# Kernel tuning notes

Hardware: AMD Instinct MI355X
Metric: run time of the kernel (lower is better)

Reference implementation:

```python
"""One layer of a conditioned bidirectional hybrid encoder trunk (parallel head groups, Hymba-style).

Inputs:
  x       (BATCH, SEQ, D_MODEL)  residual stream
  c       (BATCH, D_MODEL)       per-sequence conditioning vector
  per-layer parameters stacked on a leading DEPTH axis, plus one T5 relative-bias table shared by all layers.
Output:
  (BATCH, SEQ, D_MODEL)

Layer:
  h   = RMSNorm(x) * (1 + scale1(c)) + shift1(c)
  one combined input projection -> columns partitioned into
      [NA q | NA k | NA v | DIFF q | DIFF k | DIFF v]
  group A: 2-D neighbourhood attention on the (ROWS x GRID_W) token grid with a learned 2-D relative bias
  group B: differential attention (softmax1 - lambda * softmax2) with T5 bucketed relative bias
  concat(groups) -> one output projection -> x += gate1(c) * out
  h2  = RMSNorm(x) * (1 + scale2(c)) + shift2(c);  x += gate2(c) * SwiGLU(h2)
Final RMSNorm.
"""
import math
import jax, jax.numpy as jnp
from jax import lax

D_MODEL = 2048
BATCH = 4
SEQ = 2048
DEPTH = 1

GRID_W = 64
HEAD_DIM = 128
MIX_WIDTH = D_MODEL
NA_WIDTH = MIX_WIDTH // 2
DA_WIDTH = MIX_WIDTH - NA_WIDTH
NA_HEADS = NA_WIDTH // HEAD_DIM
DA_HEADS = DA_WIDTH // HEAD_DIM
DA_QK_DIM = HEAD_DIM // 2
NA_WIN_ROWS_MAX = 8
NA_WIN_COLS = 16
T5_BUCKETS = 32
T5_MAX_DIST = 128
D_FF = -(-8 * D_MODEL // (3 * 256)) * 256
Q_BLOCK = 128
EPS = 1e-6
PROJ_WIDTH = 3 * NA_WIDTH + 2 * DA_HEADS * 2 * DA_QK_DIM + DA_WIDTH


def rms_norm(x, g):
    xf = x.astype(jnp.float32)
    y = xf * lax.rsqrt(jnp.mean(xf * xf, axis=-1, keepdims=True) + EPS)
    return (y * g.astype(jnp.float32)).astype(x.dtype)


def neighbourhood_attention(q, k, v, rpb):
    B, S, H, dh = q.shape
    rows = S // GRID_W
    kr = min(NA_WIN_ROWS_MAX, rows)
    kc = NA_WIN_COLS
    qg = q.reshape(B, rows, GRID_W, H, dh)
    kg = k.reshape(B, rows, GRID_W, H, dh)
    vg = v.reshape(B, rows, GRID_W, H, dh)
    r = jnp.arange(rows)
    row_start = jnp.clip(r - kr // 2, 0, rows - kr)
    key_rows = row_start[:, None] + jnp.arange(kr)[None, :]
    k_band = kg[:, key_rows]
    v_band = vg[:, key_rows]
    cidx = jnp.arange(GRID_W)
    col_start = jnp.clip(cidx - kc // 2, 0, GRID_W - kc)
    in_win = (cidx[None, :] >= col_start[:, None]) & (cidx[None, :] < col_start[:, None] + kc)
    rel_r = key_rows - r[:, None] + NA_WIN_ROWS_MAX - 1
    rel_c = jnp.clip(cidx[None, :] - cidx[:, None], -(kc - 1), kc - 1) + NA_WIN_COLS - 1
    bias = rpb.astype(jnp.float32)[:, rel_r[:, None, :, None], rel_c[None, :, None, :]]
    s = jnp.einsum('brqhd,brjkhd->bhrqjk', qg, k_band).astype(jnp.float32) * (dh ** -0.5)
    s = s + bias[None]
    s = jnp.where(in_win[:, None, :], s, -jnp.inf)
    p = jax.nn.softmax(s.reshape(B, H, rows, GRID_W, kr * GRID_W), axis=-1)
    p = p.reshape(B, H, rows, GRID_W, kr, GRID_W).astype(v.dtype)
    o = jnp.einsum('bhrqjk,brjkhd->brqhd', p, v_band)
    return o.reshape(B, S, H * dh)


def t5_bucket(rel):
    nb = T5_BUCKETS // 2
    ret = jnp.where(rel > 0, nb, 0)
    n = jnp.abs(rel)
    max_exact = nb // 2
    nf = jnp.maximum(n, 1).astype(jnp.float32)
    large = max_exact + (jnp.log(nf / max_exact) / math.log(T5_MAX_DIST / max_exact)
                         * (nb - max_exact)).astype(jnp.int32)
    large = jnp.minimum(large, nb - 1)
    return ret + jnp.where(n < max_exact, n, large)


def differential_attention(q, k, v, t5_table, lam):
    B, S, H, _, dq = q.shape
    nblk = S // Q_BLOCK
    kpos = jnp.arange(S)
    q_blocks = jnp.moveaxis(q.reshape(B, nblk, Q_BLOCK, H, 2, dq), 1, 0)
    starts = jnp.arange(nblk) * Q_BLOCK
    table = t5_table.astype(jnp.float32)
    scale = dq ** -0.5

    def block_fn(args):
        qb, start = args
        qpos = start + jnp.arange(Q_BLOCK)
        bias = jnp.transpose(table[t5_bucket(kpos[None, :] - qpos[:, None])], (2, 0, 1))
        s = jnp.einsum('bqhmd,bkhmd->bhmqk', qb, k).astype(jnp.float32) * scale
        s = s + bias[None, :, None]
        p = jax.nn.softmax(s, axis=-1)
        a = (p[:, :, 0] - lam * p[:, :, 1]).astype(v.dtype)
        return jnp.einsum('bhqk,bkhd->bqhd', a, v)

    o = lax.map(block_fn, (q_blocks, starts))
    return jnp.moveaxis(o, 0, 1).reshape(B, S, H, v.shape[-1])


def setup_inputs(seed: int = 0) -> dict:
    key = jax.random.key(seed)
    ks = jax.random.split(key, 20)
    f32 = jnp.float32
    D = D_MODEL
    nrm = lambda k, shape, s: jax.random.normal(k, shape, f32) * s
    return {
        "x": nrm(ks[0], (BATCH, SEQ, D), 1.0),
        "c": nrm(ks[1], (BATCH, D), 1.0),
        "w_ada": nrm(ks[2], (DEPTH, D, 6 * D), 0.5 * D ** -0.5),
        "b_ada": nrm(ks[3], (DEPTH, 6 * D), 0.01),
        "norm1_g": 1.0 + nrm(ks[4], (DEPTH, D), 0.02),
        "w_in": nrm(ks[5], (DEPTH, D, PROJ_WIDTH), D ** -0.5),
        "na_rpb": nrm(ks[6], (DEPTH, NA_HEADS, 2 * NA_WIN_ROWS_MAX - 1, 2 * NA_WIN_COLS - 1), 0.5),
        "na_out_g": 1.0 + nrm(ks[7], (DEPTH, NA_WIDTH), 0.02),
        "da_lambda": nrm(ks[8], (DEPTH, 4, DA_QK_DIM), 0.1),
        "da_subln_g": 1.0 + nrm(ks[9], (DEPTH, HEAD_DIM), 0.02),
        "t5_table": nrm(ks[10], (T5_BUCKETS, DA_HEADS), 0.5),
        "w_out": nrm(ks[11], (DEPTH, MIX_WIDTH, D), MIX_WIDTH ** -0.5),
        "norm2_g": 1.0 + nrm(ks[12], (DEPTH, D), 0.02),
        "w_gate": nrm(ks[13], (DEPTH, D, D_FF), D ** -0.5),
        "w_up": nrm(ks[14], (DEPTH, D, D_FF), D ** -0.5),
        "w_down": nrm(ks[15], (DEPTH, D_FF, D), D_FF ** -0.5),
        "final_g": 1.0 + nrm(ks[16], (D,), 0.02),
    }


def reference(x, c, w_ada, b_ada, norm1_g, w_in, na_rpb, na_out_g, da_lambda, da_subln_g,
              t5_table, w_out, norm2_g, w_gate, w_up, w_down, final_g):
    B, S, D = x.shape
    cs = jax.nn.silu(c)
    o1 = NA_WIDTH
    o2 = o1 + NA_WIDTH
    o3 = o2 + NA_WIDTH
    o4 = o3 + DA_HEADS * 2 * DA_QK_DIM
    o5 = o4 + DA_HEADS * 2 * DA_QK_DIM
    for layer in range(DEPTH):
        mod = cs @ w_ada[layer] + b_ada[layer]
        sh1, sc1, g1, sh2, sc2, g2 = jnp.split(mod, 6, axis=-1)

        h = rms_norm(x, norm1_g[layer]) * (1 + sc1[:, None]) + sh1[:, None]
        proj = h @ w_in[layer]
        na_q = proj[..., :o1].reshape(B, S, NA_HEADS, HEAD_DIM)
        na_k = proj[..., o1:o2].reshape(B, S, NA_HEADS, HEAD_DIM)
        na_v = proj[..., o2:o3].reshape(B, S, NA_HEADS, HEAD_DIM)
        da_q = proj[..., o3:o4].reshape(B, S, DA_HEADS, 2, DA_QK_DIM)
        da_k = proj[..., o4:o5].reshape(B, S, DA_HEADS, 2, DA_QK_DIM)
        da_v = proj[..., o5:].reshape(B, S, DA_HEADS, HEAD_DIM)

        na_o = rms_norm(neighbourhood_attention(na_q, na_k, na_v, na_rpb[layer]), na_out_g[layer])

        lam_init = 0.8 - 0.6 * math.exp(-0.3 * layer)
        lp = da_lambda[layer].astype(jnp.float32)
        lam = jnp.exp(jnp.sum(lp[0] * lp[1])) - jnp.exp(jnp.sum(lp[2] * lp[3])) + lam_init
        da_o = differential_attention(da_q, da_k, da_v, t5_table, lam)
        da_o = (rms_norm(da_o, da_subln_g[layer]) * (1.0 - lam_init)).reshape(B, S, DA_WIDTH)

        mix = jnp.concatenate([na_o, da_o], axis=-1) @ w_out[layer]
        x = x + g1[:, None] * mix

        h2 = rms_norm(x, norm2_g[layer]) * (1 + sc2[:, None]) + sh2[:, None]
        ff = (jax.nn.silu(h2 @ w_gate[layer]) * (h2 @ w_up[layer])) @ w_down[layer]
        x = x + g2[:, None] * ff
    return rms_norm(x, final_g)
```

## Files before the change

kernel.hip:

```cpp
#include <hip/hip_runtime.h>
#include <cstdio>
#include <cstdint>

typedef unsigned short bf16_t;
constexpr int BATCH = 4, SEQ = 2048, D = 2048, M = BATCH * SEQ;
constexpr int NH = 8, HD = 128, DQ = 64, PW = 6144, DFF = 5632;
constexpr int O_NAQ = 0, O_NAK = 1024, O_NAV = 2048, O_DAQ = 3072, O_DAK = 4096, O_DAV = 5120;
constexpr float EPS = 1e-6f;
constexpr float LOG2E = 1.4426950408889634f;
constexpr float C_NA = 0.08838834764831845f * LOG2E;
constexpr float C_DA = 0.125f * LOG2E;
constexpr float LAM_INIT = 0.2f;

constexpr size_t MiB = 1u << 20;
constexpr size_t WS_CTL = 0, CTL_BYTES = 1 * MiB;
constexpr int    CW_BAR = 4096;
constexpr size_t CTL_MOD = 128 * 1024;
constexpr size_t CTL_SSNA = 320 * 1024, CTL_SS1 = 352 * 1024, CTL_SS2 = 384 * 1024;
constexpr size_t WS_BGU = 1 * MiB;
constexpr size_t WS_WIN = 2 * MiB, WS_WOUT = 26 * MiB, WS_WGU = 34 * MiB, WS_WD = 78 * MiB;
constexpr size_t WS_H = 100 * MiB;
constexpr size_t WS_PROJ = 132 * MiB;
constexpr size_t WS_X1 = 228 * MiB;
constexpr size_t WS_A2 = 292 * MiB;
constexpr size_t WS_END = 324 * MiB;

__device__ __forceinline__ float bf2f(bf16_t v) { return __uint_as_float(((unsigned)v) << 16); }
__device__ __forceinline__ bf16_t f2bf(float f) { unsigned u = __float_as_uint(f); return (bf16_t)((u + 0x7fffu + ((u >> 16) & 1u)) >> 16); }
__device__ __forceinline__ unsigned pk2(float lo, float hi) { return (unsigned)f2bf(lo) | ((unsigned)f2bf(hi) << 16); }
__device__ __forceinline__ float silu_f(float v) { return v / (1.f + __expf(-v)); }
__device__ __forceinline__ float silu_fast(float v) { return v * __builtin_amdgcn_rcpf(1.f + __builtin_amdgcn_exp2f(-v * LOG2E)); }
__device__ __forceinline__ int t5_bucket(int rel) {
    const int n = rel < 0 ? -rel : rel; int b;
// ... 245 lines not shown
#undef PG8_SA
#undef PG8_SB
#undef PG8_STAGE
#undef PG8_LDA
#undef PG8_LDB
#undef PG8_MMA
#undef PG8_WAIT_V
#undef PG8_WAIT_L
#undef PG8_BAR
#undef PG8_SCHED
}
}

constexpr int NWAVES = 8;
constexpr int RING_OFF = 0, RING_BYTES = 131072;
constexpr int LDSCTL_OFF = RING_BYTES, MISC_OFF = LDSCTL_OFF + 320;
constexpr int LDS_BYTES = 147456;
#define GAS __attribute__((address_space(1)))
#define LAS __attribute__((address_space(3)))
typedef unsigned v4u __attribute__((ext_vector_type(4)));
typedef float f32x4 __attribute__((ext_vector_type(4)));
typedef short bf16x8 __attribute__((ext_vector_type(8)));
typedef GAS unsigned gu32;
#define RLX_AGENT __ATOMIC_RELAXED, __HIP_MEMORY_SCOPE_AGENT
#define LDS_WAIT() asm volatile("s_waitcnt lgkmcnt(0)" ::: "memory")
#define VM_WAIT() asm volatile("s_waitcnt vmcnt(0)" ::: "memory")

#define XB_TMO      128
#define XB_XCNT(j)  (256  + 64 * (j))
#define XB_XSUB(j)  (1280 + 64 * (j))
#define XB_XGEN(j)  (2304 + 64 * (j))
#define XB_TOP      3328
// ... 178 lines not shown

namespace att {
using bf16x8 = __attribute__((ext_vector_type(8))) short;
using s16x4  = __attribute__((ext_vector_type(4))) short;
using f32x16 = __attribute__((ext_vector_type(16))) float;
using u32x4  = __attribute__((ext_vector_type(4))) unsigned;
using f32x4  = __attribute__((ext_vector_type(4))) float;
#define ALAS __attribute__((address_space(3)))
#define SBAR() __builtin_amdgcn_sched_barrier(0)
constexpr int QBLK = 32, KVBLK = 64, NW = 8;
#ifndef ATT_SDEPTH
#define ATT_SDEPTH 1
#endif
constexpr float THR = 4.f;
constexpr int SHM_V = KVBLK * 128 * 2;
constexpr int L_V = 0, L_K = 2 * SHM_V, L_WS = L_K + 2 * 16384, L_LUT = L_WS + NW * 64 * 4, L_MISC = L_LUT + 4096, L_END = L_MISC + 256;
__device__ __forceinline__ int crow(int r, int hi) { return (r & 3) + 8 * (r >> 2) + 4 * hi; }
__device__ __forceinline__ unsigned cvtpk(float lo, float hi) { unsigned r; asm volatile("v_cvt_pk_bf16_f32 %0, %1, %2" : "=v"(r) : "v"(lo), "v"(hi)); return r; }
template <int DQK> __device__ __forceinline__ int kswz(int row, int colB) {
    if (DQK == 128) return row * 256 + (colB ^ ((row & 7) << 4));
    return row * 128 + (colB ^ (((row >> 1) & 7) << 4));
}
__device__ __forceinline__ int v_st(int k, int c) { const int kk = (k & ~0xC) | ((k & 4) << 1) | ((k & 8) >> 1); return ((kk >> 3) * 4 + (c >> 5)) * 512 + ((kk & 7) * 32 + (c & 31)) * 2; }
__device__ __forceinline__ int v_rd_base(int lane) { return ((lane & 3) << 3) | (((lane >> 2) & 3) << 6) | (((lane >> 4) & 1) << 5) | (((lane >> 5) & 1) << 8); }
constexpr int v_rd_off(int d0, int ks, int half) { return d0 * 512 + ks * 4096 + half * 2048; }
template <int OFF> __device__ __forceinline__ s16x4 tr_read(int vb) {
    s16x4 r; asm volatile("ds_read_b64_tr_b16 %0, %1 offset:%2" : "=&v"(r) : "v"(vb), "i"(OFF) : "memory"); return r;
}
template <int D0> __device__ __forceinline__ void pv_one(f32x16& od, int vb, bf16x8 pa0, bf16x8 pa1, bf16x8 pa2, bf16x8 pa3) {
    const s16x4 l0 = tr_read<v_rd_off(D0, 0, 0)>(vb), h0 = tr_read<v_rd_off(D0, 0, 1)>(vb), l1 = tr_read<v_rd_off(D0, 1, 0)>(vb), h1 = tr_read<v_rd_off(D0, 1, 1)>(vb);
    const s16x4 l2 = tr_read<v_rd_off(D0, 2, 0)>(vb), h2 = tr_read<v_rd_off(D0, 2, 1)>(vb), l3 = tr_read<v_rd_off(D0, 3, 0)>(vb), h3 = tr_read<v_rd_off(D0, 3, 1)>(vb);
// ... 30 lines not shown
    float ps = 0;
#pragma unroll
    for (int r = 0; r < 16; ++r) ps += p0[r];
#pragma unroll
    for (int r = 0; r < 16; ++r) ps += p1[r];
    { auto rr = __builtin_amdgcn_permlane32_swap(__float_as_uint(ps), __float_as_uint(ps), false, false);
      ps = __uint_as_float(rr[0]) + __uint_as_float(rr[1]); }
    l_reg = l_reg * alpha + ps;
#define PK4(P, BASE, OUT) do { unsigned a0 = cvtpk(P[BASE + 0], P[BASE + 1]), a1 = cvtpk(P[BASE + 2], P[BASE + 3]);   \
    unsigned b0 = cvtpk(P[BASE + 4], P[BASE + 5]), b1 = cvtpk(P[BASE + 6], P[BASE + 7]);                              \
    auto r0 = __builtin_amdgcn_permlane32_swap(a0, b0, false, false); auto r1 = __builtin_amdgcn_permlane32_swap(a1, b1, false, false); \
    u32x4 w = {r0[0], r1[0], r0[1], r1[1]}; OUT = *reinterpret_cast<bf16x8*>(&w); } while (0)
    PK4(p0, 0, pa0); PK4(p0, 8, pa1); PK4(p1, 0, pa2); PK4(p1, 8, pa3);
#undef PK4
}
template <int DQK> __device__ __forceinline__ void qkt(f32x16& p0, f32x16& p1, const ALAS char* Ks, const bf16x8* qr, int r32, int hi) {
#pragma unroll
    for (int d0 = 0; d0 < DQK / 16; ++d0) { const int cb = (d0 * 16 + hi * 8) * 2;
        const bf16x8 b0 = *reinterpret_cast<const ALAS bf16x8*>(Ks + kswz<DQK>(r32, cb));
        const bf16x8 b1 = *reinterpret_cast<const ALAS bf16x8*>(Ks + kswz<DQK>(32 + r32, cb));
        p0 = __builtin_amdgcn_mfma_f32_32x32x16_bf16(b0, qr[d0], p0, 0, 0, 0);
        p1 = __builtin_amdgcn_mfma_f32_32x32x16_bf16(b1, qr[d0], p1, 0, 0, 0); }
}

struct DaBias {
    const ALAS float* lut; float cneg, cpos; int q0w, lbase;
    __device__ __forceinline__ void init(int j, f32x16& p0, f32x16& p1) const {
        const int k0 = j * KVBLK, rel_min = k0 - q0w - 31, rel_max = k0 + 63 - q0w;
        if (rel_min >= 91) {
#pragma unroll
            for (int r = 0; r < 16; ++r) { p0[r] = cpos; p1[r] = cpos; }
        } else if (rel_max <= -91) {
#pragma unroll
            for (int r = 0; r < 16; ++r) { p0[r] = cneg; p1[r] = cneg; }
        } else {
            const ALAS float* lp = lut + (k0 + lbase);
#pragma unroll
            for (int r = 0; r < 16; ++r) { p0[r] = lp[crow(r, 0)]; p1[r] = lp[32 + crow(r, 0)]; }
        }
    }
};
struct NaBias {
    const ALAS float* tab; int bs, rw, rsw, lbase; unsigned mask0, mask1;
    __device__ __forceinline__ void init(int j, f32x16& p0, f32x16& p1) const {
        const int kr = bs + j; const float NEG = -INFINITY;
        if (kr < rsw || kr >= rsw + 8) {
#pragma unroll
            for (int r = 0; r < 16; ++r) { p0[r] = NEG; p1[r] = NEG; }
        } else {
            const ALAS float* lp = tab + ((kr - rw + 7) * 32 + lbase);
#pragma unroll
            for (int r = 0; r < 16; ++r) { const float a = lp[crow(r, 0)], b = lp[32 + crow(r, 0)];
                p0[r] = ((mask0 >> r) & 1u) ? a : NEG; p1[r] = ((mask1 >> r) & 1u) ? b : NEG; }
        }
    }
};

template <int DQK, class Bias, int SDEPTH>
__device__ __forceinline__ void attn_pass(const bf16_t* __restrict__ Qb, const bf16_t* __restrict__ Kh, const bf16_t* __restrict__ Vh, int NT, const Bias& B,
                                          ALAS char* lds, f32x16 (&o)[4], float& l_reg) {
    const int tid = threadIdx.x, wid = __builtin_amdgcn_readfirstlane(tid >> 6), lane = tid & 63, r32 = lane & 31, hi = lane >> 5;
    ALAS char* V_lds = lds + L_V; ALAS char* K_lds = lds + L_K; constexpr int SHM_K = KVBLK * DQK * 2;
    ALAS float* ws = (ALAS float*)(lds + L_WS) + wid * 64; ALAS float* al_l = ws + 32;
    float m_reg = -1e30f; l_reg = 0.f;
#pragma unroll
    for (int d = 0; d < 4; ++d)
#pragma unroll
        for (int r = 0; r < 16; ++r) o[d][r] = 0.f;
    bf16x8 qr[DQK / 16];
    { const char* Qt = (const char*)(Qb + (size_t)(wid * QBLK) * PW); const unsigned qo = (unsigned)((r32 * PW + hi * 8) * 2);
#pragma unroll
    for (int d0 = 0; d0 < DQK / 16; ++d0) qr[d0] = *reinterpret_cast<const bf16x8*>(Qt + qo + d0 * 32); }
    const int sr = tid >> 4, sc = (tid & 15) * 8, vst0 = v_st(sr, sc), vst1 = v_st(32 + sr, sc);
    const int ksr = DQK == 128 ? sr : (tid >> 3), ksc = DQK == 128 ? sc : (tid & 7) * 8;
    const int vb0 = (int)(uintptr_t)V_lds + v_rd_base(lane);
    const char* Vt = (const char*)Vh; const char* Kt = (const char*)Kh;
    const unsigned voV0 = (unsigned)((sr * PW + sc) * 2), voV1 = voV0 + 32u * PW * 2u, voK0 = (unsigned)((ksr * PW + ksc) * 2), voK1 = voK0 + 32u * PW * 2u;
    struct { bf16x8 vs0, vs1, ks0, ks1; } sr_[SDEPTH];
#define SLOAD(i, k0) do { const char* vt_ = Vt + (size_t)(k0) * (PW * 2); const char* kt_ = Kt + (size_t)(k0) * (PW * 2); \
    sr_[i].vs0 = *reinterpret_cast<const bf16x8*>(vt_ + voV0); sr_[i].vs1 = *reinterpret_cast<const bf16x8*>(vt_ + voV1); \
    sr_[i].ks0 = *reinterpret_cast<const bf16x8*>(kt_ + voK0); if (DQK == 128) sr_[i].ks1 = *reinterpret_cast<const bf16x8*>(kt_ + voK1); } while (0)
#define SWRITE(b, i) do { *(ALAS bf16x8*)(V_lds + (b) * SHM_V + vst0) = sr_[i].vs0; *(ALAS bf16x8*)(V_lds + (b) * SHM_V + vst1) = sr_[i].vs1; \
    *(ALAS bf16x8*)(K_lds + (b) * SHM_K + kswz<DQK>(ksr, ksc * 2)) = sr_[i].ks0; if (DQK == 128) *(ALAS bf16x8*)(K_lds + (b) * SHM_K + kswz<DQK>(32 + ksr, ksc * 2)) = sr_[i].ks1; } while (0)
#define SWAIT() do { if (SDEPTH == 1) asm volatile("s_waitcnt vmcnt(0)" ::: "memory"); else if (DQK == 128) asm volatile("s_waitcnt vmcnt(4)" ::: "memory"); else asm volatile("s_waitcnt vmcnt(3)" ::: "memory"); } while (0)
#define RESC(a) do { if (__any((a) < 1.f)) { if (hi == 0) al_l[r32] = (a); asm volatile("s_waitcnt lgkmcnt(0)" ::: "memory"); \
    _Pragma("unroll") for (int d = 0; d < 4; ++d) _Pragma("unroll") for (int r = 0; r < 16; ++r) o[d][r] *= al_l[crow(r, hi)]; } } while (0)
    f32x16 pA0, pA1, pB0, pB1; float alA, alB; bf16x8 pa0, pa1, pa2, pa3;
    constexpr int SE = 0, SO = SDEPTH - 1;
    SLOAD(SE, 0); asm volatile("s_waitcnt vmcnt(0)" ::: "memory"); SWRITE(0, SE); __syncthreads();
    B.init(0, pA0, pA1); qkt<DQK>(pA0, pA1, K_lds, qr, r32, hi); partialSM(pA0, pA1, m_reg, alA);
    SLOAD(SO, KVBLK); if (SDEPTH == 2) { if (2 < NT) SLOAD(SE, 2 * KVBLK); }
    SWAIT(); SWRITE(1, SO); __syncthreads();
    for (int j = 1; j + 1 < NT; j += 2) {
        SBAR(); B.init(j, pB0, pB1); qkt<DQK>(pB0, pB1, K_lds + SHM_K, qr, r32, hi);
        finishSM(pA0, pA1, alA, l_reg, pa0, pa1, pa2, pa3); SBAR();
        SLOAD(SO, (j + SDEPTH) * KVBLK); SBAR();
        pv_d0(o, vb0, pa0, pa1, pa2, pa3); partialSM(pB0, pB1, m_reg, alB);
        __syncthreads(); SWAIT(); SWRITE(0, SE);
        RESC(alB); __syncthreads();
        SBAR(); B.init(j + 1, pA0, pA1); qkt<DQK>(pA0, pA1, K_lds, qr, r32, hi);
        finishSM(pB0, pB1, alB, l_reg, pa0, pa1, pa2, pa3); SBAR();
        if (SDEPTH == 1 || j + 3 < NT) SLOAD(SE, (j + 1 + SDEPTH) * KVBLK); SBAR();
        pv_d0(o, vb0 + SHM_V, pa0, pa1, pa2, pa3); partialSM(pA0, pA1, m_reg, alA);
        __syncthreads(); SWAIT(); SWRITE(1, SO);
        RESC(alA); __syncthreads();
    }
    SBAR(); B.init(NT - 1, pB0, pB1); qkt<DQK>(pB0, pB1, K_lds + SHM_K, qr, r32, hi);
    finishSM(pA0, pA1, alA, l_reg, pa0, pa1, pa2, pa3); SBAR();
    pv_d0(o, vb0, pa0, pa1, pa2, pa3); partialSM(pB0, pB1, m_reg, alB);
    __syncthreads(); RESC(alB);
    finishSM(pB0, pB1, alB, l_reg, pa0, pa1, pa2, pa3); SBAR();
    pv_d0(o, vb0 + SHM_V, pa0, pa1, pa2, pa3);
    asm volatile("s_waitcnt vmcnt(0)" ::: "memory");
    __syncthreads();
#undef SLOAD
#undef SWRITE
#undef SWAIT
#undef RESC
}
__device__ __forceinline__ void normalize_o(f32x16 (&o)[4], float l_reg, ALAS float* ws, int r32, int hi) {
    if (hi == 0) ws[r32] = l_reg; asm volatile("s_waitcnt lgkmcnt(0)" ::: "memory");
#pragma unroll
    for (int r = 0; r < 16; ++r) { const float rl = __builtin_amdgcn_rcpf(ws[crow(r, hi)]);
#pragma unroll
        for (int d = 0; d < 4; ++d) o[d][r] *= rl; }
    asm volatile("s_waitcnt lgkmcnt(0)" ::: "memory");
}
__device__ __forceinline__ void row_sumsq(const f32x16 (&o)[4], ALAS float* scr, ALAS float* rowss, int lane, int r32, int hi) {
#pragma unroll
    for (int r = 0; r < 16; ++r) { float s = 0.f;
#pragma unroll
        for (int d = 0; d < 4; ++d) s += o[d][r] * o[d][r];
        scr[crow(r, hi) * 33 + r32] = s; }
// ... 22 lines not shown
    const int tid = threadIdx.x, wid = __builtin_amdgcn_readfirstlane(tid >> 6), lane = tid & 63, r32 = lane & 31, hi = lane >> 5;
    const int b = u >> 6, h = (u >> 3) & 7, qb = u & 7;
    ALAS float* lut = (ALAS float*)(lds + L_LUT); ALAS float* misc = (ALAS float*)(lds + L_MISC);
    { const int rel = tid - 256; lut[tid] = A.t5[t5_bucket(rel) * NH + h] * LOG2E; }
    if (wid == 0) { float a = A.lamp[lane] * A.lamp[64 + lane], c = A.lamp[128 + lane] * A.lamp[192 + lane];
#pragma unroll
        for (int off = 1; off < 64; off <<= 1) { a += __shfl_xor(a, off); c += __shfl_xor(c, off); }
        if (lane == 0) misc[0] = __expf(a) - __expf(c) + LAM_INIT; }
    __syncthreads();
    const float lam = misc[0];
    const size_t tok0 = (size_t)b * SEQ + qb * 256, ktok0 = (size_t)b * SEQ;
    DaBias B; B.lut = lut; B.cneg = A.t5[15 * NH + h] * LOG2E; B.cpos = A.t5[31 * NH + h] * LOG2E; B.q0w = qb * 256 + wid * 32; B.lbase = 256 - B.q0w - r32 + 4 * hi;
    ALAS float* ws = (ALAS float*)(lds + L_WS) + wid * 64;
    f32x16 o[4]; float l_reg; int nt = SEQ / KVBLK; asm volatile("" : "+s"(nt));
    float* scr_g = A.scratch + ((size_t)u * NW + wid) * (64 * 64);
    attn_pass<64, DaBias, ATT_SDEPTH>(A.PROJ + tok0 * PW + O_DAQ + h * HD, A.PROJ + ktok0 * PW + O_DAK + h * HD, A.PROJ + ktok0 * PW + O_DAV + h * HD, nt, B, lds, o, l_reg);
    int lane1 = lane; asm volatile("" : "+v"(lane1)); const int r32a = lane1 & 31, hia = lane1 >> 5;
    normalize_o(o, l_reg, ws, r32a, hia);
    { char* sp = (char*)scr_g; const unsigned so = (unsigned)lane1 * 16u;
#pragma unroll
      for (int i = 0; i < 16; ++i) { const int d = i >> 2, g = i & 3; *(f32x4*)(sp + so + i * 1024) = (f32x4){o[d][4 * g], o[d][4 * g + 1], o[d][4 * g + 2], o[d][4 * g + 3]}; } }
    attn_pass<64, DaBias, ATT_SDEPTH>(A.PROJ + tok0 * PW + O_DAQ + h * HD + 64, A.PROJ + ktok0 * PW + O_DAK + h * HD + 64, A.PROJ + ktok0 * PW + O_DAV + h * HD, nt, B, lds, o, l_reg);
    int lane2 = lane; asm volatile("" : "+v"(lane2)); const int r32b = lane2 & 31, hib = lane2 >> 5;
    normalize_o(o, l_reg, ws, r32b, hib);
    asm volatile("s_waitcnt vmcnt(0)" ::: "memory");
    { unsigned long long spv = (unsigned long long)(uintptr_t)(A.scratch + ((size_t)u * NW + wid) * (64 * 64)); asm volatile("" : "+s"(spv));
      const char* sp = (const char*)(uintptr_t)spv; const unsigned so = (unsigned)lane2 * 16u;
#pragma unroll
      for (int i = 0; i < 16; ++i) { const int d = i >> 2, g = i & 3; const f32x4 v = *(const f32x4*)(sp + so + i * 1024);
          o[d][4 * g] = v[0] - lam * o[d][4 * g]; o[d][4 * g + 1] = v[1] - lam * o[d][4 * g + 1]; o[d][4 * g + 2] = v[2] - lam * o[d][4 * g + 2]; o[d][4 * g + 3] = v[3] - lam * o[d][4 * g + 3]; } }
    ALAS float* scr = (ALAS float*)(lds + L_V + wid * 8192);
    row_sumsq(o, scr, ws, lane2, r32b, hib);
    float gs[4];
#pragma unroll
    for (int d = 0; d < 4; ++d) gs[d] = A.subg[d * 32 + r32b] * (1.f - LAM_INIT);
#pragma unroll
    for (int r = 0; r < 16; ++r) { const float rstd = rsqrtf(ws[crow(r, hib)] * (1.f / HD) + EPS);
#pragma unroll
        for (int d = 0; d < 4; ++d) o[d][r] = o[d][r] * rstd * gs[d]; }
    asm volatile("s_waitcnt lgkmcnt(0)" ::: "memory");
    ALAS bf16_t* stg = (ALAS bf16_t*)(lds + L_V) + wid * (32 * 128);
    store_rows_bf16(o, stg, A.AO + (tok0 + wid * 32) * D + 1024 + h * HD, lane2, r32b, hib);
    __syncthreads();
}
__device__ __forceinline__ void na_unit(const AttnArgs& A, int u, ALAS char* lds) {
    const int tid = threadIdx.x, wid = __builtin_amdgcn_readfirstlane(tid >> 6), lane = tid & 63, r32 = lane & 31, hi = lane >> 5;
    const int b = u >> 6, h = (u >> 3) & 7, rblk = u & 7, r0 = rblk * 4;
    ALAS float* tab = (ALAS float*)(lds + L_LUT);
    for (int i = tid; i < 1024; i += NW * 64) tab[i] = 0.f;
    __syncthreads();
    if (tid < 15 * 32) { const int rr = tid >> 5, cc = tid & 31; if (cc < 31) tab[64 + rr * 32 + cc] = A.rpb[(h * 15 + rr) * 31 + cc] * LOG2E; }
    __syncthreads();
    const int bs = min(max(r0 - 4, 0), 24), be = min(max(r0 + 3 - 4, 0), 24) + 7; int NT = be - bs + 1; NT += NT & 1;
    const int rw = r0 + (wid >> 1), qc = 32 * (wid & 1) + r32, cs = min(max(qc - 8, 0), 48);
    NaBias B; B.tab = tab; B.bs = bs; B.rw = rw; B.rsw = min(max(rw - 4, 0), 24); B.lbase = 64 + 4 * hi - qc + 15;
    unsigned m0 = 0u, m1 = 0u;
#pragma unroll
    for (int r = 0; r < 16; ++r) { const int kc = crow(r, hi); if (kc >= cs && kc < cs + 16) m0 |= 1u << r; if (kc + 32 >= cs && kc + 32 < cs + 16) m1 |= 1u << r; }
    B.mask0 = m0; B.mask1 = m1;
    const size_t tok0 = (size_t)b * SEQ + r0 * 64, ktok0 = (size_t)b * SEQ + bs * 64;
    ALAS float* ws = (ALAS float*)(lds + L_WS) + wid * 64;
    f32x16 o[4]; float l_reg;
    attn_pass<128, NaBias, ATT_SDEPTH>(A.PROJ + tok0 * PW + O_NAQ + h * HD, A.PROJ + ktok0 * PW + O_NAK + h * HD, A.PROJ + ktok0 * PW + O_NAV + h * HD, NT, B, lds, o, l_reg);
    int lane2 = lane; asm volatile("" : "+v"(lane2)); const int r32b = lane2 & 31, hib = lane2 >> 5;
    normalize_o(o, l_reg, ws, r32b, hib);
    ALAS float* scr = (ALAS float*)(lds + L_V + wid * 8192);
    row_sumsq(o, scr, ws, lane2, r32b, hib);
    if (hib == 0) atomicAdd(A.ssna + tok0 + wid * 32 + r32b, ws[r32b]);
    float gs[4];
#pragma unroll
    for (int d = 0; d < 4; ++d) gs[d] = A.gout[h * HD + d * 32 + r32b];
#pragma unroll
    for (int r = 0; r < 16; ++r)
#pragma unroll
        for (int d = 0; d < 4; ++d) o[d][r] *= gs[d];
    ALAS bf16_t* stg = (ALAS bf16_t*)(lds + L_V) + wid * (32 * 128);
    store_rows_bf16(o, stg, A.AO + (tok0 + wid * 32) * D + h * HD, lane2, r32b, hib);
    __syncthreads();
}
#undef SBAR
}

struct Args { const float* in[17]; float* out; unsigned char* ws; int ph_lo, ph_hi, li, pad; };
enum { PH_0A = 0, PH_0B = 1, PH_1 = 2, PH_2 = 3, PH_3 = 4, PH_4 = 5, PH_5 = 6, PH_6 = 7, PH_N = 8 };
__global__ void __launch_bounds__(NWAVES * 64, 2) mega(Args args) {
    extern __shared__ __attribute__((aligned(16))) unsigned char lds[];
    Frame F;
    F.lds = (LAS unsigned char*)lds;
    F.MISC = (volatile LAS unsigned*)(F.lds + MISC_OFF);
    F.tid = threadIdx.x; F.lane = F.tid & 63; F.wave = __builtin_amdgcn_readfirstlane(F.tid >> 6);
    F.G = gridDim.x; { const int bx = blockIdx.x; F.vcu = (F.G % 8 == 0) ? (bx % 8) * (F.G / 8) + bx / 8 : bx; }
    unsigned char* ws = args.ws;
    F.ctl = (gu32*)(ws + WS_CTL);
    const float* x = args.in[0]; const float* c = args.in[1]; const float* w_ada = args.in[2]; const float* b_ada = args.in[3];
    const float* norm1_g = args.in[4]; const float* w_in = args.in[5]; const float* w_out = args.in[11];
    const float* norm2_g = args.in[12]; const float* w_gate = args.in[13]; const float* w_up = args.in[14]; const float* w_down = args.in[15]; const float* final_g = args.in[16];
    float* mod = (float*)(ws + CTL_MOD); float* ssna = (float*)(ws + CTL_SSNA); float* ss1 = (float*)(ws + CTL_SS1); float* ss2 = (float*)(ws + CTL_SS2);
    float* bgu = (float*)(ws + WS_BGU);
    bf16_t* Win_t = (bf16_t*)(ws + WS_WIN); bf16_t* Wout_t = (bf16_t*)(ws + WS_WOUT); bf16_t* Wgu_t = (bf16_t*)(ws + WS_WGU); bf16_t* Wd_t = (bf16_t*)(ws + WS_WD);
    bf16_t* H = (bf16_t*)(ws + WS_H); bf16_t* AO = H; bf16_t* PROJ = (bf16_t*)(ws + WS_PROJ); bf16_t* ACT = PROJ;
    float* X1 = (float*)(ws + WS_X1); bf16_t* A2 = (bf16_t*)(ws + WS_A2);
    for (int u = F.tid; u < (LDS_BYTES - LDSCTL_OFF) / 4; u += NWAVES * 64) ((LAS unsigned*)(F.lds + LDSCTL_OFF))[u] = 0u;
    __syncthreads();
    XcdBarrier bar = xcd_barrier_post((unsigned*)(F.ctl + CW_BAR) + args.li * XCD_BAR_WORDS, F.MISC + 8);
    const int lo = args.ph_lo, hi = args.ph_hi;
#define IN(k) (lo <= (k) && (k) < hi)
#define SEAM(k) do { if (IN(k) && IN((k) + 1)) xcd_barrier(bar); } while (0)

    if (IN(PH_0A)) { P0Args a{c, w_ada, b_ada, w_in, w_out, w_gate, w_up, w_down, mod, Win_t, Wout_t, Wgu_t, Wd_t}; p0a_phase(F, a); __syncthreads(); }
    SEAM(PH_0A);
    if (IN(PH_0B)) { p0b_phase(F, x, mod, norm1_g, H, Wgu_t, bgu); }
    SEAM(PH_0B);
    if (IN(PH_1)) {
        pg8::Gemm g{H, Win_t, M, PW, D}; pg8::StaticOrder S; S.init(M, PW, F.G, (int)blockIdx.x);
        pg8::EpiProj E{PROJ};
        pg8::gemm_phase<pg8::EpiProj, pg8::StaticOrder, true, true>(F.lds + RING_OFF, g, S, E);
    }
    SEAM(PH_1);
    if (IN(PH_2)) {
        att::AttnArgs A{PROJ, AO, ssna, (float*)(ws + WS_A2), args.in[6], args.in[7], args.in[8], args.in[9], args.in[10]};
        for (int u = F.vcu; u < 256; u += F.G) att::da_unit(A, u, (LAS char*)F.lds);
        for (int u = F.vcu; u < 256; u += F.G) att::na_unit(A, u, (LAS char*)F.lds);
    }
    SEAM(PH_2);
    if (IN(PH_3)) {
        pg8::Gemm g{AO, Wout_t, M, D, D}; pg8::StaticOrder S; S.init(M, D, F.G, (int)blockIdx.x);
        pg8::EpiMix E{x, mod, norm2_g, ssna, X1, A2, ss1};
        pg8::gemm_phase<pg8::EpiMix, pg8::StaticOrder, true, true>(F.lds + RING_OFF, g, S, E);
    }
    SEAM(PH_3);
    if (IN(PH_4)) {
        pg8::Gemm g{A2, Wgu_t, M, 2 * DFF, D}; pg8::StaticOrder S; S.init(M, 2 * DFF, F.G, (int)blockIdx.x);
        pg8::EpiGU E{ss1, bgu, ACT};
        pg8::gemm_phase<pg8::EpiGU, pg8::StaticOrder, true, true>(F.lds + RING_OFF, g, S, E);
    }
    SEAM(PH_4);
    if (IN(PH_5)) {
        pg8::Gemm g{ACT, Wd_t, M, D, DFF}; pg8::StaticOrder S; S.init(M, D, F.G, (int)blockIdx.x);
        pg8::EpiDown E{X1, mod, args.out, ss2};
        pg8::gemm_phase<pg8::EpiDown, pg8::StaticOrder, true, true>(F.lds + RING_OFF, g, S, E);
    }
    SEAM(PH_5);
    if (IN(PH_6)) { p6_phase(F, args.out, ss2, final_g); }
#undef IN
#undef SEAM
}

extern "C" void kernel_launch(void* const* d_in, const int* in_sizes, int n_in, void* d_out, int out_size, void* d_ws, size_t ws_size, hipStream_t stream) {
    static int grid = 0;
    if (grid == 0) {
        if (n_in != 17 || out_size != M * D || ws_size < WS_END) { fprintf(stderr, "kernel_launch: unexpected shapes n_in %d out %d ws %zu\n", n_in, out_size, ws_size); grid = -1; return; }
        int dev = 0, cus = 0, per_cu = 0;
        if (hipGetDevice(&dev) != hipSuccess || hipDeviceGetAttribute(&cus, hipDeviceAttributeMultiprocessorCount, dev) != hipSuccess) { grid = -1; return; }
        if (hipFuncSetAttribute((const void*)mega, hipFuncAttributeMaxDynamicSharedMemorySize, LDS_BYTES) != hipSuccess) { fprintf(stderr, "kernel_launch: hipFuncSetAttribute failed\n"); grid = -1; return; }
// ... 17 lines not shown
```

Measured before the change: 1.060 ms.

## Use direct global-to-LDS loads for attention K/V and a dedicated NA pass

Replaces register-staged K/V tile loads in the attention pass with global_load_lds copies straight into LDS, using precomputed inverse swizzle offsets. Adds a separate neighbourhood-attention loop that stages Q in LDS, skips tiles outside each wave's row window, and no longer pads NT to an even count. The LDS map moves the control area to the top so the Q buffer fits, and a compile-time PROBE_REP switch for repeating phases is added (off by default). Aims to cut VGPR pressure and the copy-through-register latency, at the cost of an extra barrier per tile in the NA loop and LDS reads for Q.

Result: no change. 1.057 ms (-0.3%).

```diff
diff --git a/kernel.hip b/kernel.hip
--- a/kernel.hip
+++ b/kernel.hip
@@ -17,6 +17,7 @@
 constexpr int    CW_BAR = 4096;
 constexpr size_t CTL_MOD = 128 * 1024;
 constexpr size_t CTL_SSNA = 320 * 1024, CTL_SS1 = 352 * 1024, CTL_SS2 = 384 * 1024;
+constexpr size_t CTL_DUMMY = 512 * 1024;
 constexpr size_t WS_BGU = 1 * MiB;
 constexpr size_t WS_WIN = 2 * MiB, WS_WOUT = 26 * MiB, WS_WGU = 34 * MiB, WS_WD = 78 * MiB;
 constexpr size_t WS_H = 100 * MiB;
@@ -292,8 +293,8 @@
 
 constexpr int NWAVES = 8;
 constexpr int RING_OFF = 0, RING_BYTES = 131072;
-constexpr int LDSCTL_OFF = RING_BYTES, MISC_OFF = LDSCTL_OFF + 320;
 constexpr int LDS_BYTES = 147456;
+constexpr int LDSCTL_OFF = LDS_BYTES - 512, MISC_OFF = LDSCTL_OFF + 320;
 #define GAS __attribute__((address_space(1)))
 #define LAS __attribute__((address_space(3)))
 typedef unsigned v4u __attribute__((ext_vector_type(4)));
@@ -502,7 +503,7 @@
 #endif
 constexpr float THR = 4.f;
 constexpr int SHM_V = KVBLK * 128 * 2;
-constexpr int L_V = 0, L_K = 2 * SHM_V, L_WS = L_K + 2 * 16384, L_LUT = L_WS + NW * 64 * 4, L_MISC = L_LUT + 4096, L_END = L_MISC + 256;
+constexpr int L_V = 0, L_K = 2 * SHM_V, L_WS = L_K + 2 * 16384, L_LUT = L_WS + NW * 64 * 4, L_MISC = L_LUT + 4096, L_Q = L_MISC + 256, QPITCH = 272, L_END = L_Q + 256 * QPITCH;
 __device__ __forceinline__ int crow(int r, int hi) { return (r & 3) + 8 * (r >> 2) + 4 * hi; }
 __device__ __forceinline__ unsigned cvtpk(float lo, float hi) { unsigned r; asm volatile("v_cvt_pk_bf16_f32 %0, %1, %2" : "=v"(r) : "v"(lo), "v"(hi)); return r; }
 template <int DQK> __device__ __forceinline__ int kswz(int row, int colB) {
@@ -563,13 +564,14 @@
     PK4(p0, 0, pa0); PK4(p0, 8, pa1); PK4(p1, 0, pa2); PK4(p1, 8, pa3);
 #undef PK4
 }
-template <int DQK> __device__ __forceinline__ void qkt(f32x16& p0, f32x16& p1, const ALAS char* Ks, const bf16x8* qr, int r32, int hi) {
-#pragma unroll
-    for (int d0 = 0; d0 < DQK / 16; ++d0) { const int cb = (d0 * 16 + hi * 8) * 2;
+template <int DQK, bool QLDS> __device__ __forceinline__ void qkt(f32x16& p0, f32x16& p1, const ALAS char* Ks, const bf16x8* qr, const ALAS char* qb, int r32, int hi) {
+#pragma unroll
+    for (int d0 = 0; d0 < DQK / 16; ++d0) { const int cb = (d0 * 16 + hi * 8) * 2; if (DQK == 128 && (d0 & 3) == 0 && d0) SBAR();
         const bf16x8 b0 = *reinterpret_cast<const ALAS bf16x8*>(Ks + kswz<DQK>(r32, cb));
         const bf16x8 b1 = *reinterpret_cast<const ALAS bf16x8*>(Ks + kswz<DQK>(32 + r32, cb));
-        p0 = __builtin_amdgcn_mfma_f32_32x32x16_bf16(b0, qr[d0], p0, 0, 0, 0);
-        p1 = __builtin_amdgcn_mfma_f32_32x32x16_bf16(b1, qr[d0], p1, 0, 0, 0); }
+        bf16x8 q; if (QLDS) q = *reinterpret_cast<const ALAS bf16x8*>(qb + d0 * 32); else q = qr[d0];
+        p0 = __builtin_amdgcn_mfma_f32_32x32x16_bf16(b0, q, p0, 0, 0, 0);
+        p1 = __builtin_amdgcn_mfma_f32_32x32x16_bf16(b1, q, p1, 0, 0, 0); }
 }
 
 struct DaBias {
@@ -599,73 +601,131 @@
         } else {
             const ALAS float* lp = tab + ((kr - rw + 7) * 32 + lbase);
 #pragma unroll
-            for (int r = 0; r < 16; ++r) { const float a = lp[crow(r, 0)], b = lp[32 + crow(r, 0)];
-                p0[r] = ((mask0 >> r) & 1u) ? a : NEG; p1[r] = ((mask1 >> r) & 1u) ? b : NEG; }
+            for (int r = 0; r < 16; ++r) { const float a = lp[crow(r, 0)]; p0[r] = ((mask0 >> r) & 1u) ? a : NEG; }
+            SBAR();
+#pragma unroll
+            for (int r = 0; r < 16; ++r) { const float b = lp[32 + crow(r, 0)]; p1[r] = ((mask1 >> r) & 1u) ? b : NEG; }
         }
     }
 };
 
-template <int DQK, class Bias, int SDEPTH>
+__device__ __forceinline__ void v_inv(int P, int& k, int& c) { const int s = P >> 5, kk = (s >> 2) * 8 + ((P & 31) >> 2); c = (s & 3) * 32 + (P & 3) * 8; k = (kk & ~0xC) | ((kk & 4) << 1) | ((kk & 8) >> 1); }
+template <int DQK> __device__ __forceinline__ void k_inv(int P, int& row, int& c) {
+    if (DQK == 128) { row = P >> 4; c = ((P & 15) ^ (row & 7)) * 8; } else { row = P >> 3; c = ((P & 7) ^ ((row >> 1) & 7)) * 8; } }
+template <int DQK, class Bias, bool QLDS>
 __device__ __forceinline__ void attn_pass(const bf16_t* __restrict__ Qb, const bf16_t* __restrict__ Kh, const bf16_t* __restrict__ Vh, int NT, const Bias& B,
                                           ALAS char* lds, f32x16 (&o)[4], float& l_reg) {
     const int tid = threadIdx.x, wid = __builtin_amdgcn_readfirstlane(tid >> 6), lane = tid & 63, r32 = lane & 31, hi = lane >> 5;
-    ALAS char* V_lds = lds + L_V; ALAS char* K_lds = lds + L_K; constexpr int SHM_K = KVBLK * DQK * 2;
+    ALAS char* V_lds = lds + L_V; ALAS char* K_lds = lds + L_K; constexpr int SHM_K = KVBLK * DQK * 2, NKI = DQK / 64;
     ALAS float* ws = (ALAS float*)(lds + L_WS) + wid * 64; ALAS float* al_l = ws + 32;
     float m_reg = -1e30f; l_reg = 0.f;
 #pragma unroll
     for (int d = 0; d < 4; ++d)
 #pragma unroll
         for (int r = 0; r < 16; ++r) o[d][r] = 0.f;
-    bf16x8 qr[DQK / 16];
-    { const char* Qt = (const char*)(Qb + (size_t)(wid * QBLK) * PW); const unsigned qo = (unsigned)((r32 * PW + hi * 8) * 2);
-#pragma unroll
-    for (int d0 = 0; d0 < DQK / 16; ++d0) qr[d0] = *reinterpret_cast<const bf16x8*>(Qt + qo + d0 * 32); }
-    const int sr = tid >> 4, sc = (tid & 15) * 8, vst0 = v_st(sr, sc), vst1 = v_st(32 + sr, sc);
-    const int ksr = DQK == 128 ? sr : (tid >> 3), ksc = DQK == 128 ? sc : (tid & 7) * 8;
+    bf16x8 qr[QLDS ? 1 : DQK / 16]; const ALAS char* qb = lds + L_Q + (wid * QBLK + r32) * QPITCH + hi * 16;
+    if (QLDS) {
+        const char* Qt = (const char*)Qb; const unsigned qo = (unsigned)(((tid >> 4) * PW + (tid & 15) * 8) * 2);
+#pragma unroll
+        for (int i = 0; i < 8; ++i) { const bf16x8 v = *reinterpret_cast<const bf16x8*>(Qt + qo + (size_t)i * (32 * PW * 2));
+            *reinterpret_cast<ALAS bf16x8*>(lds + L_Q + ((tid >> 4) + 32 * i) * QPITCH + (tid & 15) * 16) = v; }
+    } else { const char* Qt = (const char*)(Qb + (size_t)(wid * QBLK) * PW); const unsigned qo = (unsigned)((r32 * PW + hi * 8) * 2);
+#pragma unroll
+        for (int d0 = 0; d0 < DQK / 16; ++d0) qr[d0] = *reinterpret_cast<const bf16x8*>(Qt + qo + d0 * 32); }
     const int vb0 = (int)(uintptr_t)V_lds + v_rd_base(lane);
     const char* Vt = (const char*)Vh; const char* Kt = (const char*)Kh;
-    const unsigned voV0 = (unsigned)((sr * PW + sc) * 2), voV1 = voV0 + 32u * PW * 2u, voK0 = (unsigned)((ksr * PW + ksc) * 2), voK1 = voK0 + 32u * PW * 2u;
-    struct { bf16x8 vs0, vs1, ks0, ks1; } sr_[SDEPTH];
-#define SLOAD(i, k0) do { const char* vt_ = Vt + (size_t)(k0) * (PW * 2); const char* kt_ = Kt + (size_t)(k0) * (PW * 2); \
-    sr_[i].vs0 = *reinterpret_cast<const bf16x8*>(vt_ + voV0); sr_[i].vs1 = *reinterpret_cast<const bf16x8*>(vt_ + voV1); \
-    sr_[i].ks0 = *reinterpret_cast<const bf16x8*>(kt_ + voK0); if (DQK == 128) sr_[i].ks1 = *reinterpret_cast<const bf16x8*>(kt_ + voK1); } while (0)
-#define SWRITE(b, i) do { *(ALAS bf16x8*)(V_lds + (b) * SHM_V + vst0) = sr_[i].vs0; *(ALAS bf16x8*)(V_lds + (b) * SHM_V + vst1) = sr_[i].vs1; \
-    *(ALAS bf16x8*)(K_lds + (b) * SHM_K + kswz<DQK>(ksr, ksc * 2)) = sr_[i].ks0; if (DQK == 128) *(ALAS bf16x8*)(K_lds + (b) * SHM_K + kswz<DQK>(32 + ksr, ksc * 2)) = sr_[i].ks1; } while (0)
-#define SWAIT() do { if (SDEPTH == 1) asm volatile("s_waitcnt vmcnt(0)" ::: "memory"); else if (DQK == 128) asm volatile("s_waitcnt vmcnt(4)" ::: "memory"); else asm volatile("s_waitcnt vmcnt(3)" ::: "memory"); } while (0)
+    unsigned koff[NKI], voff[2];
+#pragma unroll
+    for (int i = 0; i < NKI; ++i) { int row, c; k_inv<DQK>((wid * NKI + i) * 64 + lane, row, c); koff[i] = (unsigned)((row * PW + c) * 2); }
+#pragma unroll
+    for (int i = 0; i < 2; ++i) { int k, c; v_inv((wid * 2 + i) * 64 + lane, k, c); voff[i] = (unsigned)((k * PW + c) * 2); }
+#define DMA_K(b, k0) do { const char* kt_ = Kt + (size_t)(k0) * (PW * 2); _Pragma("unroll") for (int i_ = 0; i_ < NKI; ++i_) \
+    __builtin_amdgcn_global_load_lds((const unsigned*)(kt_ + koff[i_]), (ALAS unsigned*)(K_lds + (b) * SHM_K + (wid * NKI + i_) * 1024), 16, 0, 0); } while (0)
+#define DMA_V(b, k0) do { const char* vt_ = Vt + (size_t)(k0) * (PW * 2); _Pragma("unroll") for (int i_ = 0; i_ < 2; ++i_) \
+    __builtin_amdgcn_global_load_lds((const unsigned*)(vt_ + voff[i_]), (ALAS unsigned*)(V_lds + (b) * SHM_V + (wid * 2 + i_) * 1024), 16, 0, 0); } while (0)
 #define RESC(a) do { if (__any((a) < 1.f)) { if (hi == 0) al_l[r32] = (a); asm volatile("s_waitcnt lgkmcnt(0)" ::: "memory"); \
     _Pragma("unroll") for (int d = 0; d < 4; ++d) _Pragma("unroll") for (int r = 0; r < 16; ++r) o[d][r] *= al_l[crow(r, hi)]; } } while (0)
     f32x16 pA0, pA1, pB0, pB1; float alA, alB; bf16x8 pa0, pa1, pa2, pa3;
-    constexpr int SE = 0, SO = SDEPTH - 1;
-    SLOAD(SE, 0); asm volatile("s_waitcnt vmcnt(0)" ::: "memory"); SWRITE(0, SE); __syncthreads();
-    B.init(0, pA0, pA1); qkt<DQK>(pA0, pA1, K_lds, qr, r32, hi); partialSM(pA0, pA1, m_reg, alA);
-    SLOAD(SO, KVBLK); if (SDEPTH == 2) { if (2 < NT) SLOAD(SE, 2 * KVBLK); }
-    SWAIT(); SWRITE(1, SO); __syncthreads();
+    DMA_K(0, 0); DMA_V(0, 0); DMA_K(1, KVBLK); DMA_V(1, KVBLK);
+    __syncthreads();
+    B.init(0, pA0, pA1); qkt<DQK, QLDS>(pA0, pA1, K_lds, qr, qb, r32, hi); partialSM(pA0, pA1, m_reg, alA);
+    __syncthreads();
     for (int j = 1; j + 1 < NT; j += 2) {
-        SBAR(); B.init(j, pB0, pB1); qkt<DQK>(pB0, pB1, K_lds + SHM_K, qr, r32, hi);
+        SBAR(); B.init(j, pB0, pB1); qkt<DQK, QLDS>(pB0, pB1, K_lds + SHM_K, qr, qb, r32, hi);
         finishSM(pA0, pA1, alA, l_reg, pa0, pa1, pa2, pa3); SBAR();
-        SLOAD(SO, (j + SDEPTH) * KVBLK); SBAR();
+        DMA_K(0, (j + 1) * KVBLK); SBAR();
         pv_d0(o, vb0, pa0, pa1, pa2, pa3); partialSM(pB0, pB1, m_reg, alB);
-        __syncthreads(); SWAIT(); SWRITE(0, SE);
-        RESC(alB); __syncthreads();
-        SBAR(); B.init(j + 1, pA0, pA1); qkt<DQK>(pA0, pA1, K_lds, qr, r32, hi);
+        __syncthreads();
+        DMA_V(0, (j + 1) * KVBLK); RESC(alB);
+        SBAR(); B.init(j + 1, pA0, pA1); qkt<DQK, QLDS>(pA0, pA1, K_lds, qr, qb, r32, hi);
         finishSM(pB0, pB1, alB, l_reg, pa0, pa1, pa2, pa3); SBAR();
-        if (SDEPTH == 1 || j + 3 < NT) SLOAD(SE, (j + 1 + SDEPTH) * KVBLK); SBAR();
+        DMA_K(1, (j + 2) * KVBLK); SBAR();
         pv_d0(o, vb0 + SHM_V, pa0, pa1, pa2, pa3); partialSM(pA0, pA1, m_reg, alA);
-        __syncthreads(); SWAIT(); SWRITE(1, SO);
-        RESC(alA); __syncthreads();
-    }
-    SBAR(); B.init(NT - 1, pB0, pB1); qkt<DQK>(pB0, pB1, K_lds + SHM_K, qr, r32, hi);
+        __syncthreads();
+        DMA_V(1, (j + 2) * KVBLK); RESC(alA);
+    }
+    SBAR(); B.init(NT - 1, pB0, pB1); qkt<DQK, QLDS>(pB0, pB1, K_lds + SHM_K, qr, qb, r32, hi);
     finishSM(pA0, pA1, alA, l_reg, pa0, pa1, pa2, pa3); SBAR();
     pv_d0(o, vb0, pa0, pa1, pa2, pa3); partialSM(pB0, pB1, m_reg, alB);
-    __syncthreads(); RESC(alB);
+    __syncthreads();
+    RESC(alB);
     finishSM(pB0, pB1, alB, l_reg, pa0, pa1, pa2, pa3); SBAR();
     pv_d0(o, vb0 + SHM_V, pa0, pa1, pa2, pa3);
     asm volatile("s_waitcnt vmcnt(0)" ::: "memory");
     __syncthreads();
-#undef SLOAD
-#undef SWRITE
-#undef SWAIT
+#undef DMA_K
+#undef DMA_V
 #undef RESC
+}
+__device__ __forceinline__ void na_pass(const bf16_t* __restrict__ Qb, const bf16_t* __restrict__ Kh, const bf16_t* __restrict__ Vh, int NT, const NaBias& B,
+                                        ALAS char* lds, f32x16 (&o)[4], float& l_reg) {
+    constexpr int DQK = 128, SHM_K = KVBLK * DQK * 2;
+    const int tid = threadIdx.x, wid = __builtin_amdgcn_readfirstlane(tid >> 6), lane = tid & 63, r32 = lane & 31, hi = lane >> 5;
+    ALAS char* V_lds = lds + L_V; ALAS char* K_lds = lds + L_K;
+    ALAS float* ws = (ALAS float*)(lds + L_WS) + wid * 64; ALAS float* al_l = ws + 32;
+    float m_reg = -1e30f; l_reg = 0.f;
+#pragma unroll
+    for (int d = 0; d < 4; ++d)
+#pragma unroll
+        for (int r = 0; r < 16; ++r) o[d][r] = 0.f;
+    const ALAS char* qb = lds + L_Q + (wid * QBLK + r32) * QPITCH + hi * 16;
+    { const char* Qt = (const char*)Qb; const unsigned qo = (unsigned)(((tid >> 4) * PW + (tid & 15) * 8) * 2);
+#pragma unroll
+      for (int i = 0; i < 8; ++i) { const bf16x8 v = *reinterpret_cast<const bf16x8*>(Qt + qo + (size_t)i * (32 * PW * 2));
+          *reinterpret_cast<ALAS bf16x8*>(lds + L_Q + ((tid >> 4) + 32 * i) * QPITCH + (tid & 15) * 16) = v; } }
+    const int vb0 = (int)(uintptr_t)V_lds + v_rd_base(lane);
+    const char* Vt = (const char*)Vh; const char* Kt = (const char*)Kh;
+    unsigned koff[2], voff[2];
+#pragma unroll
+    for (int i = 0; i < 2; ++i) { int row, c; k_inv<DQK>((wid * 2 + i) * 64 + lane, row, c); koff[i] = (unsigned)((row * PW + c) * 2); }
+#pragma unroll
+    for (int i = 0; i < 2; ++i) { int k, c; v_inv((wid * 2 + i) * 64 + lane, k, c); voff[i] = (unsigned)((k * PW + c) * 2); }
+#define DMA_KV(b, k0) do { const char* kt_ = Kt + (size_t)(k0) * (PW * 2); const char* vt_ = Vt + (size_t)(k0) * (PW * 2); _Pragma("unroll") for (int i_ = 0; i_ < 2; ++i_) { \
+    __builtin_amdgcn_global_load_lds((const unsigned*)(kt_ + koff[i_]), (ALAS unsigned*)(K_lds + (b) * SHM_K + (wid * 2 + i_) * 1024), 16, 0, 0); \
+    __builtin_amdgcn_global_load_lds((const unsigned*)(vt_ + voff[i_]), (ALAS unsigned*)(V_lds + (b) * SHM_V + (wid * 2 + i_) * 1024), 16, 0, 0); } } while (0)
+    DMA_KV(0, 0); DMA_KV(1, KVBLK);
+    __syncthreads();
+    for (int j = 0; j < NT; ++j) {
+        const int buf = j & 1, kr = B.bs + j;
+        if (kr >= B.rsw && kr < B.rsw + 8) {
+            f32x16 p0, p1; float al; bf16x8 pa0, pa1, pa2, pa3;
+            B.init(j, p0, p1); SBAR();
+            qkt<DQK, true>(p0, p1, K_lds + buf * SHM_K, nullptr, qb, r32, hi);
+            partialSM(p0, p1, m_reg, al);
+            if (__any(al < 1.f)) { if (hi == 0) al_l[r32] = al; asm volatile("s_waitcnt lgkmcnt(0)" ::: "memory");
+#pragma unroll
+                for (int d = 0; d < 4; ++d)
+#pragma unroll
+                    for (int r = 0; r < 16; ++r) o[d][r] *= al_l[crow(r, hi)]; }
+            finishSM(p0, p1, al, l_reg, pa0, pa1, pa2, pa3); SBAR();
+            pv_d0(o, vb0 + buf * SHM_V, pa0, pa1, pa2, pa3);
+        }
+        __syncthreads();
+        if (j + 2 < NT) DMA_KV(buf, (j + 2) * KVBLK);
+    }
+    asm volatile("s_waitcnt vmcnt(0)" ::: "memory");
+    __syncthreads();
+#undef DMA_KV
 }
 __device__ __forceinline__ void normalize_o(f32x16 (&o)[4], float l_reg, ALAS float* ws, int r32, int hi) {
     if (hi == 0) ws[r32] = l_reg; asm volatile("s_waitcnt lgkmcnt(0)" ::: "memory");
@@ -718,13 +778,13 @@
     ALAS float* ws = (ALAS float*)(lds + L_WS) + wid * 64;
     f32x16 o[4]; float l_reg; int nt = SEQ / KVBLK; asm volatile("" : "+s"(nt));
     float* scr_g = A.scratch + ((size_t)u * NW + wid) * (64 * 64);
-    attn_pass<64, DaBias, ATT_SDEPTH>(A.PROJ + tok0 * PW + O_DAQ + h * HD, A.PROJ + ktok0 * PW + O_DAK + h * HD, A.PROJ + ktok0 * PW + O_DAV + h * HD, nt, B, lds, o, l_reg);
+    attn_pass<64, DaBias, false>(A.PROJ + tok0 * PW + O_DAQ + h * HD, A.PROJ + ktok0 * PW + O_DAK + h * HD, A.PROJ + ktok0 * PW + O_DAV + h * HD, nt, B, lds, o, l_reg);
     int lane1 = lane; asm volatile("" : "+v"(lane1)); const int r32a = lane1 & 31, hia = lane1 >> 5;
     normalize_o(o, l_reg, ws, r32a, hia);
     { char* sp = (char*)scr_g; const unsigned so = (unsigned)lane1 * 16u;
 #pragma unroll
       for (int i = 0; i < 16; ++i) { const int d = i >> 2, g = i & 3; *(f32x4*)(sp + so + i * 1024) = (f32x4){o[d][4 * g], o[d][4 * g + 1], o[d][4 * g + 2], o[d][4 * g + 3]}; } }
-    attn_pass<64, DaBias, ATT_SDEPTH>(A.PROJ + tok0 * PW + O_DAQ + h * HD + 64, A.PROJ + ktok0 * PW + O_DAK + h * HD + 64, A.PROJ + ktok0 * PW + O_DAV + h * HD, nt, B, lds, o, l_reg);
+    attn_pass<64, DaBias, false>(A.PROJ + tok0 * PW + O_DAQ + h * HD + 64, A.PROJ + ktok0 * PW + O_DAK + h * HD + 64, A.PROJ + ktok0 * PW + O_DAV + h * HD, nt, B, lds, o, l_reg);
     int lane2 = lane; asm volatile("" : "+v"(lane2)); const int r32b = lane2 & 31, hib = lane2 >> 5;
     normalize_o(o, l_reg, ws, r32b, hib);
     asm volatile("s_waitcnt vmcnt(0)" ::: "memory");
@@ -755,7 +815,7 @@
     __syncthreads();
     if (tid < 15 * 32) { const int rr = tid >> 5, cc = tid & 31; if (cc < 31) tab[64 + rr * 32 + cc] = A.rpb[(h * 15 + rr) * 31 + cc] * LOG2E; }
     __syncthreads();
-    const int bs = min(max(r0 - 4, 0), 24), be = min(max(r0 + 3 - 4, 0), 24) + 7; int NT = be - bs + 1; NT += NT & 1;
+    const int bs = min(max(r0 - 4, 0), 24), be = min(max(r0 + 3 - 4, 0), 24) + 7; const int NT = be - bs + 1;
     const int rw = r0 + (wid >> 1), qc = 32 * (wid & 1) + r32, cs = min(max(qc - 8, 0), 48);
     NaBias B; B.tab = tab; B.bs = bs; B.rw = rw; B.rsw = min(max(rw - 4, 0), 24); B.lbase = 64 + 4 * hi - qc + 15;
     unsigned m0 = 0u, m1 = 0u;
@@ -765,7 +825,7 @@
     const size_t tok0 = (size_t)b * SEQ + r0 * 64, ktok0 = (size_t)b * SEQ + bs * 64;
     ALAS float* ws = (ALAS float*)(lds + L_WS) + wid * 64;
     f32x16 o[4]; float l_reg;
-    attn_pass<128, NaBias, ATT_SDEPTH>(A.PROJ + tok0 * PW + O_NAQ + h * HD, A.PROJ + ktok0 * PW + O_NAK + h * HD, A.PROJ + ktok0 * PW + O_NAV + h * HD, NT, B, lds, o, l_reg);
+    na_pass(A.PROJ + tok0 * PW + O_NAQ + h * HD, A.PROJ + ktok0 * PW + O_NAK + h * HD, A.PROJ + ktok0 * PW + O_NAV + h * HD, NT, B, lds, o, l_reg);
     int lane2 = lane; asm volatile("" : "+v"(lane2)); const int r32b = lane2 & 31, hib = lane2 >> 5;
     normalize_o(o, l_reg, ws, r32b, hib);
     ALAS float* scr = (ALAS float*)(lds + L_V + wid * 8192);
@@ -785,6 +845,7 @@
 #undef SBAR
 }
 
+static_assert(att::L_END <= LDSCTL_OFF && RING_BYTES <= LDSCTL_OFF, "LDS map");
 struct Args { const float* in[17]; float* out; unsigned char* ws; int ph_lo, ph_hi, li, pad; };
 enum { PH_0A = 0, PH_0B = 1, PH_1 = 2, PH_2 = 3, PH_3 = 4, PH_4 = 5, PH_5 = 6, PH_6 = 7, PH_N = 8 };
 __global__ void __launch_bounds__(NWAVES * 64, 2) mega(Args args) {
@@ -810,38 +871,43 @@
     const int lo = args.ph_lo, hi = args.ph_hi;
 #define IN(k) (lo <= (k) && (k) < hi)
 #define SEAM(k) do { if (IN(k) && IN((k) + 1)) xcd_barrier(bar); } while (0)
-
-    if (IN(PH_0A)) { P0Args a{c, w_ada, b_ada, w_in, w_out, w_gate, w_up, w_down, mod, Win_t, Wout_t, Wgu_t, Wd_t}; p0a_phase(F, a); __syncthreads(); }
+#ifndef PROBE_REP
+#define PROBE_REP 0
+#endif
+#define NREP(k) (((PROBE_REP >> (k)) & 1) ? 2 : 1)
+#define ACCP(k, rep, p) ((((PROBE_REP >> (k)) & 1) && (rep) == 0) ? (float*)(ws + CTL_DUMMY) : (p))
+
+    if (IN(PH_0A)) for (int rep = 0; rep < NREP(PH_0A); ++rep) { P0Args a{c, w_ada, b_ada, w_in, w_out, w_gate, w_up, w_down, ACCP(PH_0A, rep, mod), Win_t, Wout_t, Wgu_t, Wd_t}; p0a_phase(F, a); __syncthreads(); }
     SEAM(PH_0A);
-    if (IN(PH_0B)) { p0b_phase(F, x, mod, norm1_g, H, Wgu_t, bgu); }
+    if (IN(PH_0B)) for (int rep = 0; rep < NREP(PH_0B); ++rep) { p0b_phase(F, x, mod, norm1_g, H, Wgu_t, bgu); }
     SEAM(PH_0B);
-    if (IN(PH_1)) {
+    if (IN(PH_1)) for (int rep = 0; rep < NREP(PH_1); ++rep) {
         pg8::Gemm g{H, Win_t, M, PW, D}; pg8::StaticOrder S; S.init(M, PW, F.G, (int)blockIdx.x);
         pg8::EpiProj E{PROJ};
         pg8::gemm_phase<pg8::EpiProj, pg8::StaticOrder, true, true>(F.lds + RING_OFF, g, S, E);
     }
     SEAM(PH_1);
-    if (IN(PH_2)) {
-        att::AttnArgs A{PROJ, AO, ssna, (float*)(ws + WS_A2), args.in[6], args.in[7], args.in[8], args.in[9], args.in[10]};
+    if (IN(PH_2)) for (int rep = 0; rep < NREP(PH_2); ++rep) {
+        att::AttnArgs A{PROJ, AO, ACCP(PH_2, rep, ssna), (float*)(ws + WS_A2), args.in[6], args.in[7], args.in[8], args.in[9], args.in[10]};
         for (int u = F.vcu; u < 256; u += F.G) att::da_unit(A, u, (LAS char*)F.lds);
         for (int u = F.vcu; u < 256; u += F.G) att::na_unit(A, u, (LAS char*)F.lds);
     }
     SEAM(PH_2);
-    if (IN(PH_3)) {
+    if (IN(PH_3)) for (int rep = 0; rep < NREP(PH_3); ++rep) {
         pg8::Gemm g{AO, Wout_t, M, D, D}; pg8::StaticOrder S; S.init(M, D, F.G, (int)blockIdx.x);
-        pg8::EpiMix E{x, mod, norm2_g, ssna, X1, A2, ss1};
+        pg8::EpiMix E{x, mod, norm2_g, ssna, X1, A2, ACCP(PH_3, rep, ss1)};
         pg8::gemm_phase<pg8::EpiMix, pg8::StaticOrder, true, true>(F.lds + RING_OFF, g, S, E);
     }
     SEAM(PH_3);
-    if (IN(PH_4)) {
+    if (IN(PH_4)) for (int rep = 0; rep < NREP(PH_4); ++rep) {
         pg8::Gemm g{A2, Wgu_t, M, 2 * DFF, D}; pg8::StaticOrder S; S.init(M, 2 * DFF, F.G, (int)blockIdx.x);
         pg8::EpiGU E{ss1, bgu, ACT};
         pg8::gemm_phase<pg8::EpiGU, pg8::StaticOrder, true, true>(F.lds + RING_OFF, g, S, E);
     }
     SEAM(PH_4);
-    if (IN(PH_5)) {
+    if (IN(PH_5)) for (int rep = 0; rep < NREP(PH_5); ++rep) {
         pg8::Gemm g{ACT, Wd_t, M, D, DFF}; pg8::StaticOrder S; S.init(M, D, F.G, (int)blockIdx.x);
-        pg8::EpiDown E{X1, mod, args.out, ss2};
+        pg8::EpiDown E{X1, mod, args.out, ACCP(PH_5, rep, ss2)};
         pg8::gemm_phase<pg8::EpiDown, pg8::StaticOrder, true, true>(F.lds + RING_OFF, g, S, E);
     }
     SEAM(PH_5);
```
